# Kernel optimization log

Measured on AMD Instinct MI355X. Metric: run time of the kernel, lower is better.

## Reference

```python
"""One inference step (DEPTH layers) of a hybrid decoder with parallel head groups.

Each layer: adaLN-modulated sandwich-RMSNorm around (a) a token-mixing sub-layer whose
mixing width D_MODEL is split into two head groups fed by ONE combined input projection:
  * retention group (RetNet, 8 heads, multi-scale decay, rotary, chunkwise-recurrent)
  * chunked spatial-gating group (gMLP SGU, 8 channel groups, causal 128x128 W_s per group)
whose outputs are concatenated and sent through ONE output projection; and (b) a dense
squared-ReLU MLP. Same weights serve a prompt group and a sample group.

Inputs:
  x_prompt  (BATCH, SEQ, D_MODEL)          positions 0..SEQ-1
  x_sample  (DEC_BATCH, DEC_SEQ, D_MODEL)  positions PAST_LEN..PAST_LEN+DEC_SEQ-1
  state_ret (DEPTH, DEC_BATCH, RET_HEADS, RET_DK, RET_DV) retention state after PAST_LEN tokens
  c_prompt  (BATCH, D_MODEL), c_sample (DEC_BATCH, D_MODEL) conditioning vectors
  weights with a leading DEPTH axis.
Outputs (tuple):
  y_prompt          (BATCH, SEQ, D_MODEL)
  y_sample          (DEC_BATCH, DEC_SEQ, D_MODEL)
  state_ret_prompt  (DEPTH, BATCH, RET_HEADS, RET_DK, RET_DV)     retention state after SEQ tokens
  state_ret_sample  (DEPTH, DEC_BATCH, RET_HEADS, RET_DK, RET_DV) retention state after PAST_LEN+DEC_SEQ tokens
  sgu_v_sample      (DEPTH, DEC_BATCH, DEC_SEQ, SGU_WIDTH)        normalised v rows of the new 128-chunk
"""
import jax, jax.numpy as jnp
from jax import lax
import numpy as np

D_MODEL = 2048
BATCH = 4
SEQ = 2048
DEPTH = 1
DEC_BATCH = 128
DEC_SEQ = 8
PAST_LEN = 16384

RET_WIDTH = D_MODEL // 2
SGU_WIDTH = D_MODEL - RET_WIDTH
RET_HEADS = 8
RET_DK = RET_WIDTH // RET_HEADS
RET_DV = RET_WIDTH // RET_HEADS
SGU_GROUPS = 8
SGU_CH = SGU_WIDTH // SGU_GROUPS
CHUNK = 128
D_FF = 4 * D_MODEL
IN_WIDTH = 4 * RET_WIDTH + 2 * SGU_WIDTH
ROPE_THETA = 10000.0
EPS = 1e-6


def rmsnorm(x, g):
    xf = x.astype(jnp.float32)
    y = xf * lax.rsqrt(jnp.mean(xf * xf, axis=-1, keepdims=True) + EPS) * g.astype(jnp.float32)
    return y.astype(x.dtype)


def layernorm(x, g, b):
    xf = x.astype(jnp.float32)
    mu = jnp.mean(xf, axis=-1, keepdims=True)
    var = jnp.mean(jnp.square(xf - mu), axis=-1, keepdims=True)
    y = (xf - mu) * lax.rsqrt(var + EPS)
    if g is not None:
        y = y * g.astype(jnp.float32) + b.astype(jnp.float32)
    return y.astype(x.dtype)


def rotary(x, pos):
    d = x.shape[-1]
    inv = 1.0 / (ROPE_THETA ** (jnp.arange(0, d, 2, dtype=jnp.float32) / d))
    ang = pos.astype(jnp.float32)[:, None] * inv[None, :]
    cos = jnp.cos(ang)[None, :, None, :]
    sin = jnp.sin(ang)[None, :, None, :]
    xf = x.astype(jnp.float32)
    x1, x2 = xf[..., : d // 2], xf[..., d // 2:]
    return jnp.concatenate([x1 * cos - x2 * sin, x1 * sin + x2 * cos], axis=-1)


def retention(q, k, v, s0, clen):
    """Chunkwise-recurrent retention, exact per-token causal.
    q, k: (B, L, H, DK) f32; v: (B, L, H, DV); s0: (B, H, DK, DV) f32.
    o_n = q_n S_n with S_n = gamma S_{n-1} + k_n^T v_n."""
    B, L, H, _ = q.shape
    n = L // clen

    def chunks(t):
        return t.astype(jnp.float32).reshape(B, n, clen, H, t.shape[-1]).transpose(1, 0, 3, 2, 4)

    qc, kc, vc = chunks(q), chunks(k), chunks(v)
    lg = jnp.log(1.0 - jnp.power(2.0, -5.0 - jnp.arange(H, dtype=jnp.float32)))
    idx = jnp.arange(clen, dtype=jnp.float32)
    diff = idx[:, None] - idx[None, :]
    dmask = jnp.where(diff[None] >= 0, jnp.exp(jnp.maximum(diff, 0.0)[None] * lg[:, None, None]), 0.0)
    cross = jnp.exp((idx + 1.0)[None, :] * lg[:, None])
    sdec = jnp.exp((clen - 1.0 - idx)[None, :] * lg[:, None])
    cdec = jnp.exp(clen * lg)

    def step(S, inp):
        qb, kb, vb = inp
        scores = jnp.einsum('bhnd,bhmd->bhnm', qb, kb) * dmask[None]
        o = jnp.einsum('bhnm,bhme->bhne', scores, vb) \
            + jnp.einsum('bhnd,bhde->bhne', qb, S) * cross[None, :, :, None]
        S_new = S * cdec[None, :, None, None] \
            + jnp.einsum('bhmd,bhme->bhde', kb * sdec[None, :, :, None], vb)
        return S_new, o

    S, o = lax.scan(step, s0.astype(jnp.float32), (qc, kc, vc))
    o = o.transpose(1, 0, 3, 2, 4).reshape(B, L, H, vc.shape[-1])
    return o, S


def spatial_gate(vn, w_s, b_s, clen):
    """gMLP spatial gating inside 128-aligned chunks, causal (lower-triangular W_s).
    vn: (B, L, SGU_WIDTH); w_s: (G, CHUNK, CHUNK); b_s: (G, CHUNK)."""
    B, L, _ = vn.shape
    n = L // clen
    vr = vn.reshape(B, n, clen, SGU_GROUPS, SGU_CH)
    tri = jnp.tril(jnp.ones((clen, clen), dtype=w_s.dtype))
    w = w_s[:, :clen, :clen] * tri[None]
    s = jnp.einsum('gts,bnsgc->bntgc', w, vr) + b_s[:, :clen].T[None, None, :, :, None]
    return s.reshape(B, L, SGU_WIDTH)


def hybrid_layer(x, c, pos, s0, w_ada, b_ada, g_pre_mix, g_post_mix, g_pre_ffn, g_post_ffn,
                 w_in, w_s, b_s, ln_g, ln_b, w_o, w_ff1, w_ff2):
    B, L, _ = x.shape
    dt = x.dtype
    mod = (jax.nn.silu(c.astype(jnp.float32)) @ w_ada.astype(jnp.float32) + b_ada.astype(jnp.float32)).astype(dt)
    sh1, sc1, gt1, sh2, sc2, gt2 = jnp.split(mod[:, None, :], 6, axis=-1)

    h = rmsnorm(x, g_pre_mix) * (1 + sc1) + sh1
    z = h @ w_in
    q, k, v, g, u, vs = jnp.split(z, np.cumsum([RET_WIDTH] * 4 + [SGU_WIDTH])[:].tolist(), axis=-1)
    q = rotary(q.reshape(B, L, RET_HEADS, RET_DK), pos)
    k = rotary(k.reshape(B, L, RET_HEADS, RET_DK), pos) * (RET_DK ** -0.5)
    v = v.reshape(B, L, RET_HEADS, RET_DV)
    clen = min(CHUNK, L)
    o, S = retention(q, k, v, s0, clen)
    o = layernorm(o, None, None).astype(dt).reshape(B, L, RET_WIDTH)
    ret_out = jax.nn.silu(g) * o

    u = jax.nn.gelu(u)
    vn = layernorm(jax.nn.gelu(vs), ln_g, ln_b)
    sgu_out = u * spatial_gate(vn, w_s, b_s, clen)

    m = jnp.concatenate([ret_out, sgu_out], axis=-1) @ w_o
    x = x + gt1 * rmsnorm(m, g_post_mix)

    h2 = rmsnorm(x, g_pre_ffn) * (1 + sc2) + sh2
    f = jnp.square(jax.nn.relu(h2 @ w_ff1)) @ w_ff2
    x = x + gt2 * rmsnorm(f, g_post_ffn)
    return x, S, vn


def setup_inputs(seed: int = 0) -> dict:
    key = jax.random.key(seed)
    ks = jax.random.split(key, 24)
    f32 = jnp.float32
    nrm = lambda k, shape, s: jax.random.normal(k, shape, f32) * s
    return {
        "x_prompt": nrm(ks[0], (BATCH, SEQ, D_MODEL), 1.0),
        "x_sample": nrm(ks[1], (DEC_BATCH, DEC_SEQ, D_MODEL), 1.0),
        "state_ret": nrm(ks[2], (DEPTH, DEC_BATCH, RET_HEADS, RET_DK, RET_DV), 0.1),
        "c_prompt": nrm(ks[3], (BATCH, D_MODEL), 1.0),
        "c_sample": nrm(ks[4], (DEC_BATCH, D_MODEL), 1.0),
        "w_ada": nrm(ks[5], (DEPTH, D_MODEL, 6 * D_MODEL), D_MODEL ** -0.5),
        "b_ada": nrm(ks[6], (DEPTH, 6 * D_MODEL), 0.02),
        "g_pre_mix": 1.0 + nrm(ks[7], (DEPTH, D_MODEL), 0.02),
        "g_post_mix": 1.0 + nrm(ks[8], (DEPTH, D_MODEL), 0.02),
        "g_pre_ffn": 1.0 + nrm(ks[9], (DEPTH, D_MODEL), 0.02),
        "g_post_ffn": 1.0 + nrm(ks[10], (DEPTH, D_MODEL), 0.02),
        "w_in": nrm(ks[11], (DEPTH, D_MODEL, IN_WIDTH), D_MODEL ** -0.5),
        "w_s": nrm(ks[12], (DEPTH, SGU_GROUPS, CHUNK, CHUNK), 0.5 * CHUNK ** -0.5),
        "b_s": 1.0 + nrm(ks[13], (DEPTH, SGU_GROUPS, CHUNK), 0.02),
        "ln_g": 1.0 + nrm(ks[14], (DEPTH, SGU_WIDTH), 0.02),
        "ln_b": nrm(ks[15], (DEPTH, SGU_WIDTH), 0.02),
        "w_o": nrm(ks[16], (DEPTH, RET_WIDTH + SGU_WIDTH, D_MODEL), (RET_WIDTH + SGU_WIDTH) ** -0.5),
        "w_ff1": nrm(ks[17], (DEPTH, D_MODEL, D_FF), D_MODEL ** -0.5),
        "w_ff2": nrm(ks[18], (DEPTH, D_FF, D_MODEL), D_FF ** -0.5),
    }


def reference(x_prompt, x_sample, state_ret, c_prompt, c_sample, w_ada, b_ada, g_pre_mix,
              g_post_mix, g_pre_ffn, g_post_ffn, w_in, w_s, b_s, ln_g, ln_b, w_o, w_ff1, w_ff2):
    pos_prompt = jnp.arange(SEQ, dtype=jnp.int32)
    pos_sample = PAST_LEN + jnp.arange(DEC_SEQ, dtype=jnp.int32)
    yp, ys = x_prompt, x_sample
    sp_list, ss_list, vs_list = [], [], []
    for l in range(DEPTH):
        w = (w_ada[l], b_ada[l], g_pre_mix[l], g_post_mix[l], g_pre_ffn[l], g_post_ffn[l],
             w_in[l], w_s[l], b_s[l], ln_g[l], ln_b[l], w_o[l], w_ff1[l], w_ff2[l])
        s0_prompt = jnp.zeros((BATCH, RET_HEADS, RET_DK, RET_DV), jnp.float32)
        yp, sp, _ = hybrid_layer(yp, c_prompt, pos_prompt, s0_prompt, *w)
        ys, ss, vn_s = hybrid_layer(ys, c_sample, pos_sample, state_ret[l], *w)
        sp_list.append(sp)
        ss_list.append(ss)
        vs_list.append(vn_s)
    state_ret_prompt = jnp.stack(sp_list)
    state_ret_sample = jnp.stack(ss_list)
    sgu_v_sample = jnp.stack(vs_list)
    return (yp, ys, state_ret_prompt, state_ret_sample, sgu_v_sample)
```

## Files before the change

kernel.hip:

```cpp
#include <hip/hip_runtime.h>
#include <hip/hip_cooperative_groups.h>
#include <cstdio>
#include <cstdint>
namespace cg = cooperative_groups;

#ifndef MK_MULTI
#define MK_MULTI 0
#endif

#define LAS __attribute__((address_space(3)))
typedef unsigned short bf16;
typedef unsigned v4u __attribute__((ext_vector_type(4)));
typedef unsigned v2u __attribute__((ext_vector_type(2)));
typedef float f32x4 __attribute__((ext_vector_type(4)));
typedef float f32x2 __attribute__((ext_vector_type(2)));
typedef short bf16x8 __attribute__((ext_vector_type(8)));
typedef short s16x4 __attribute__((ext_vector_type(4)));

namespace pg8 {
typedef unsigned short bf16_t;
typedef unsigned u32x4 __attribute__((ext_vector_type(4)));
constexpr int BM = 256, BK = 64, HALF = 128, HTB = HALF * BK * 2, STAGE_BYTES = 8 * HTB, NXCD = 8, WGM = 8;

__host__ __device__ __forceinline__ int lds_byte(int r, int c) { const int st = (r >> 4) * 2 + (c >> 5), rr = r & 15, cc = c & 31, ob = rr * 64 + cc * 2; return st * 1024 + (ob ^ (((ob >> 9) & 1) << 5)); }
// ... 29 lines not shown
        if (ACT == 1) { if (sec == 3) return silu_(v); if (sec >= 4) return gelu_tanh_(v); return v; }
        if (ACT == 2) { const float r = v > 0.f ? v : 0.f; return r * r; }
        return v;
    }
    __device__ __forceinline__ void operator()(const f32x4 (&acc)[2][2][4][2], const Unit& u, int wr, int wc, int fr, int fq) const {
        const int kq = u.pn / nNr; const int row0 = u.pm * BM + wr * 64 + fr; const int colt = (u.pn - kq * nNr) * BM; const int sec = colt >> 10;
        const int col0 = colt + wc * 32 + 8 * fq; bf16_t* Ob = O + (kq == 0 ? (size_t)0 : kq == 1 ? st1 : kq == 2 ? st2 : st3);
#pragma unroll
        for (int ai = 0; ai < 2; ++ai)
#pragma unroll
            for (int m = 0; m < 4; ++m) { bf16_t* rowp = Ob + (size_t)(row0 + ai * HALF + m * 16) * ldc + col0;
#pragma unroll
                for (int bj = 0; bj < 2; ++bj) { f32x4 v0 = acc[ai][bj][m][0], v1 = acc[ai][bj][m][1];
                    if (ACT != 0) {
#pragma unroll
                        for (int e = 0; e < 4; ++e) { v0[e] = act(v0[e], sec); v1[e] = act(v1[e], sec); } }
                    u32x4 w; w.x = cvt_pk_bf16(v0[0], v0[1]); w.y = cvt_pk_bf16(v0[2], v0[3]); w.z = cvt_pk_bf16(v1[0], v1[1]); w.w = cvt_pk_bf16(v1[2], v1[3]);
                    *(u32x4*)(rowp + bj * HALF) = w; } }
    }
};

template <class Epi, class Sched, bool ALIGN_EPI = false, bool SP2 = false>
__device__ __forceinline__ void gemm_phase(LAS unsigned char* lds, const Gemm g, const Sched& S, const Epi& E) {
    const int tid = threadIdx.x, wid = __builtin_amdgcn_readfirstlane(tid >> 6), lane = tid & 63, wr = wid >> 2, wc = wid & 3, fr = lane & 15, fq = lane >> 4;
    const int K = g.K, nt = K / BK;
    unsigned voffA[2], voffB[2];
#pragma unroll
    for (int i = 0; i < 2; ++i) { int R, C; stage_rc(tid * 16 + i * 8192, R, C); const int Rb = Epi::PERM ? ((R & ~31) + perm32(R & 31)) : R;
        voffA[i] = (unsigned)(R * g.ld + C) * 2u; voffB[i] = (unsigned)(Rb * g.ld + C) * 2u; }
    const size_t kstep = (size_t)(BK * 2);
    const size_t hstep = (size_t)HALF * g.ld * 2;
    const size_t tstep = 2 * hstep;
    const unsigned ldsw = (unsigned)wid * 1024u;
    const int aoff = lds_byte(wr * 64 + fr, fq * 8), boff = lds_byte(wc * 32 + fr, fq * 8);
#define PG8_SA(b, h) (((b) * 2 + (h)) * HTB)
#define PG8_SB(b, h) ((4 + (b) * 2 + (h)) * HTB)
#define PG8_STAGE(bufoff, gbase, voff) do { _Pragma("unroll") for (int _i = 0; _i < 2; ++_i) \
        __builtin_amdgcn_global_load_lds((const unsigned*)((const char*)(gbase) + (voff)[_i]), (LAS unsigned*)(lds + (bufoff) + ldsw + _i * 8192), 16, 0, 0); } while (0)
#define PG8_LDA(dst, b, h) do { _Pragma("unroll") for (int m = 0; m < 4; ++m) _Pragma("unroll") for (int k = 0; k < 2; ++k) dst[m][k] = *(const LAS bf16x8*)(lds + PG8_SA(b, h) + aoff + m * 2048 + k * 1024); } while (0)
#define PG8_LDB(dst, b, h) do { _Pragma("unroll") for (int n = 0; n < 2; ++n) _Pragma("unroll") for (int k = 0; k < 2; ++k) dst[n][k] = *(const LAS bf16x8*)(lds + PG8_SB(b, h) + boff + n * 2048 + k * 1024); } while (0)
#define PG8_MMA(ai, bj, At, Bt) do { __builtin_amdgcn_s_setprio(1); _Pragma("unroll") for (int m = 0; m < 4; ++m) _Pragma("unroll") for (int n = 0; n < 2; ++n) _Pragma("unroll") for (int k = 0; k < 2; ++k) \
        acc[ai][bj][m][n] = __builtin_amdgcn_mfma_f32_16x16x32_bf16(Bt[n][k], At[m][k], acc[ai][bj][m][n], 0, 0, 0); __builtin_amdgcn_s_setprio(0); } while (0)
#define PG8_WAIT_V(n) asm volatile("s_waitcnt vmcnt(" #n ")" ::: "memory")
#define PG8_WAIT_L(n) asm volatile("s_waitcnt lgkmcnt(" #n ")" ::: "memory")
#define PG8_BAR __builtin_amdgcn_s_barrier()
#define PG8_SCHED __builtin_amdgcn_sched_barrier(0)
    Unit cur, nxt; int ui = 0;
    if (!S.next(0, cur)) return;
    f32x4 acc[2][2][4][2];
#pragma unroll
    for (int a = 0; a < 2; ++a)
#pragma unroll
        for (int b = 0; b < 2; ++b)
#pragma unroll
            for (int m = 0; m < 4; ++m)
#pragma unroll
                for (int n = 0; n < 2; ++n) acc[a][b][m][n] = (f32x4){0.f, 0.f, 0.f, 0.f};
    bf16x8 At[4][2], B0[2][2], B1[2][2];
    #define PG8_UA(u) ((const char*)g.A + (size_t)(u).pm * tstep + (size_t)((u).pn / g.nNr) * K * 2)
#define PG8_UB(u) ((const char*)g.Bt + (size_t)((u).pn % g.nNr) * tstep + (size_t)((u).pn / g.nNr) * K * 2)
    const char* cA = PG8_UA(cur); const char* cB = PG8_UB(cur);
    S.a_ready(cur);
    if constexpr (SP2) {
        PG8_STAGE(PG8_SB(0, 0), cB, voffB); PG8_STAGE(PG8_SB(0, 1), cB + hstep, voffB); PG8_STAGE(PG8_SA(0, 0), cA, voffA); PG8_STAGE(PG8_SA(0, 1), cA + hstep, voffA);
        if (wr == 1) PG8_BAR;
        PG8_WAIT_V(2); PG8_BAR;
        PG8_STAGE(PG8_SB(1, 0), cB + kstep, voffB); PG8_STAGE(PG8_SA(1, 0), cA + kstep, voffA); PG8_STAGE(PG8_SB(1, 1), cB + hstep + kstep, voffB);
        PG8_WAIT_V(6); PG8_BAR;
    } else {
        PG8_STAGE(PG8_SB(0, 0), cB, voffB); PG8_STAGE(PG8_SA(0, 0), cA, voffA); PG8_STAGE(PG8_SB(0, 1), cB + hstep, voffB); PG8_STAGE(PG8_SA(0, 1), cA + hstep, voffA);
        if (wr == 1) PG8_BAR;
        PG8_WAIT_V(4); PG8_BAR;
        PG8_STAGE(PG8_SB(1, 0), cB + kstep, voffB); PG8_STAGE(PG8_SA(1, 0), cA + kstep, voffA); PG8_STAGE(PG8_SB(1, 1), cB + hstep + kstep, voffB);
        PG8_WAIT_V(6); PG8_BAR;
    }
    for (;;) {
        const bool has_next = S.next(ui + 1, nxt);
        const char* nA = has_next ? PG8_UA(nxt) : cA; const char* nB = has_next ? PG8_UB(nxt) : cB;
        for (int t = 0; t < nt; t += 2) {
            const bool last = (t == nt - 2);
            const char* a1 = cA + (size_t)(t + 1) * kstep;
            const char* a2 = last ? nA : cA + (size_t)(t + 2) * kstep; const char* b2 = last ? nB : cB + (size_t)(t + 2) * kstep;
            const char* a3 = a2 + kstep; const char* b3 = b2 + kstep;
            if (last && has_next) S.a_ready(nxt);
            if constexpr (SP2) {
            PG8_LDB(B0, 0, 0); PG8_LDB(B1, 0, 1); PG8_SCHED; PG8_LDA(At, 0, 0); PG8_STAGE(PG8_SA(1, 1), a1 + hstep, voffA);
            PG8_WAIT_V(8); PG8_WAIT_L(0); PG8_BAR; PG8_MMA(0, 0, At, B0); PG8_MMA(0, 1, At, B1); PG8_BAR; PG8_SCHED;
            PG8_LDA(At, 0, 1); PG8_STAGE(PG8_SB(0, 0), b2, voffB); PG8_STAGE(PG8_SB(0, 1), b2 + hstep, voffB); PG8_STAGE(PG8_SA(0, 0), a2, voffA);
            PG8_WAIT_V(8); PG8_WAIT_L(0); PG8_BAR; PG8_MMA(1, 0, At, B0); PG8_MMA(1, 1, At, B1); PG8_BAR; PG8_SCHED;
            PG8_LDB(B0, 1, 0); PG8_LDB(B1, 1, 1); PG8_SCHED; PG8_LDA(At, 1, 0); PG8_STAGE(PG8_SA(0, 1), a2 + hstep, voffA);
            PG8_WAIT_V(8); PG8_WAIT_L(0); PG8_BAR; PG8_MMA(0, 0, At, B0); PG8_MMA(0, 1, At, B1); PG8_BAR; PG8_SCHED;
            PG8_LDA(At, 1, 1); PG8_STAGE(PG8_SB(1, 0), b3, voffB); PG8_STAGE(PG8_SB(1, 1), b3 + hstep, voffB); PG8_STAGE(PG8_SA(1, 0), a3, voffA);
            PG8_WAIT_V(8); PG8_WAIT_L(0); PG8_BAR; PG8_MMA(1, 0, At, B0); PG8_MMA(1, 1, At, B1); PG8_BAR; PG8_SCHED;
            } else {
            PG8_LDB(B0, 0, 0); PG8_SCHED; PG8_LDA(At, 0, 0); PG8_STAGE(PG8_SA(1, 1), a1 + hstep, voffA);
            PG8_WAIT_L(8); PG8_BAR; PG8_WAIT_L(0); PG8_MMA(0, 0, At, B0); PG8_BAR; PG8_SCHED;
            PG8_LDB(B1, 0, 1); PG8_STAGE(PG8_SB(0, 0), b2, voffB);
            PG8_BAR; PG8_WAIT_L(0); PG8_MMA(0, 1, At, B1); PG8_BAR;
            PG8_LDA(At, 0, 1); PG8_STAGE(PG8_SA(0, 0), a2, voffA);
            PG8_BAR; PG8_WAIT_L(0); PG8_MMA(1, 0, At, B0); PG8_BAR; PG8_SCHED;
            PG8_STAGE(PG8_SB(0, 1), b2 + hstep, voffB);
            PG8_WAIT_V(6); PG8_BAR; PG8_MMA(1, 1, At, B1); PG8_BAR;
            PG8_LDB(B0, 1, 0); PG8_SCHED; PG8_LDA(At, 1, 0); PG8_STAGE(PG8_SA(0, 1), a2 + hstep, voffA);
            PG8_WAIT_L(8); PG8_BAR; PG8_WAIT_L(0); PG8_MMA(0, 0, At, B0); PG8_BAR; PG8_SCHED;
            PG8_LDB(B1, 1, 1); PG8_STAGE(PG8_SB(1, 0), b3, voffB);
            PG8_BAR; PG8_WAIT_L(0); PG8_MMA(0, 1, At, B1); PG8_BAR;
            PG8_LDA(At, 1, 1); PG8_STAGE(PG8_SA(1, 0), a3, voffA);
            PG8_BAR; PG8_WAIT_L(0); PG8_MMA(1, 0, At, B0); PG8_BAR; PG8_SCHED;
            PG8_STAGE(PG8_SB(1, 1), b3 + hstep, voffB);
            PG8_WAIT_V(6); PG8_BAR; PG8_MMA(1, 1, At, B1); PG8_BAR;
            }
        }
        if constexpr (ALIGN_EPI) { if (wr == 0) PG8_BAR; }
        if constexpr (!Epi::AFTER_DRAIN) { E(acc, cur, wr, wc, fr, fq); S.done(cur); }
        if (!has_next) break;
#pragma unroll
        for (int a = 0; a < 2; ++a)
#pragma unroll
            for (int b = 0; b < 2; ++b)
#pragma unroll
                for (int m = 0; m < 4; ++m)
#pragma unroll
                    for (int n = 0; n < 2; ++n) acc[a][b][m][n] = (f32x4){0.f, 0.f, 0.f, 0.f};
        cur = nxt; cA = nA; cB = nB; ++ui;
        if constexpr (ALIGN_EPI) { if (wr == 1) PG8_BAR; }
    }
    PG8_WAIT_V(0);
    if constexpr (!ALIGN_EPI) { if (wr == 0) PG8_BAR; }
    PG8_BAR;
#undef PG8_UA
#undef PG8_UB
#undef PG8_SA
#undef PG8_SB
#undef PG8_STAGE
#undef PG8_LDA
#undef PG8_LDB
#undef PG8_MMA
#undef PG8_WAIT_V
#undef PG8_WAIT_L
#undef PG8_BAR
#undef PG8_SCHED
}
}

constexpr int NWAVES = 8, NTHREADS = 512;
constexpr int D = 2048, MP = 8192, MS = 1024, M = MP + MS, LP = 2048, LS = 8, BP = 4, BS = 128;
constexpr int INW = 6144, DFF = 8192, NH = 8, DK = 128, SGW = 1024, NMOD = 6 * D, NMODROWS = BP + BS;
constexpr int NCH = LP / 128;
constexpr int PAST = 16384;
constexpr float EPS = 1e-6f;
constexpr int ZQ = 0, ZK = 1024, ZV = 2048, ZG = 3072, ZU = 4096, ZVS = 5120;
constexpr size_t OUT_Y = 0, OUT_SP = (size_t)M * D, OUT_SS = OUT_SP + (size_t)BP * NH * DK * DK, OUT_VN = OUT_SS + (size_t)BS * NH * DK * DK;
constexpr size_t MiB = 1u << 20;
constexpr size_t WS_WIN = 1 * MiB, WS_WO = 25 * MiB, WS_W1 = 33 * MiB, WS_W2 = 65 * MiB, WS_MOD = 97 * MiB, WS_ROPE = 104 * MiB;
constexpr size_t WS_H = 106 * MiB, WS_CAT = 142 * MiB, WS_MB = 178 * MiB, WS_VN = 214 * MiB, WS_Z = 230 * MiB, WS_KV = 338 * MiB, WS_SPV = 370 * MiB;
constexpr size_t WS_F1 = 230 * MiB, WS_P3 = 386 * MiB, WS_END = 422 * MiB;
static_assert(WS_F1 + (size_t)M * DFF * 2 <= WS_P3, "f1 overlay");
static_assert(WS_Z + (size_t)M * INW * 2 <= WS_KV, "z");
constexpr int LDS_BYTES = 147456;
constexpr int RS = 272, TILE_B = 128 * RS;
static_assert(4 * TILE_B <= LDS_BYTES, "tiles");

struct Args { const float* in[19]; float* out; unsigned char* ws; int ph_lo, ph_hi; };

__device__ __forceinline__ unsigned pk2(float lo, float hi) { return pg8::cvt_pk_bf16(lo, hi); }
__device__ __forceinline__ float bf_lo(unsigned u) { return __uint_as_float(u << 16); }
__device__ __forceinline__ float bf_hi(unsigned u) { return __uint_as_float(u & 0xffff0000u); }
__device__ __forceinline__ float bf1(bf16 b) { return __uint_as_float(((unsigned)b) << 16); }
__device__ __forceinline__ bf16 f2bf(float f) { return (bf16)(pk2(f, 0.f) & 0xffffu); }
__device__ __forceinline__ float wave_sum(float v) {
#pragma unroll
    for (int o = 1; o < 64; o <<= 1) v += __shfl_xor(v, o);
    return v;
}
__device__ __forceinline__ float sum16(float v) { v += __shfl_xor(v, 1); v += __shfl_xor(v, 2); v += __shfl_xor(v, 4); v += __shfl_xor(v, 8); return v; }
__device__ __forceinline__ float log2gamma(int h) { return log2f(1.0f - exp2f(-5.0f - (float)h)); }
__device__ __forceinline__ int modrow(int m) { return m < MP ? (m >> 11) : BP + ((m - MP) >> 3); }

__device__ __forceinline__ bf16x8 ld_row(LAS unsigned char* tile, int r0, int k0, int lane) {
    return *(const LAS bf16x8*)(tile + (r0 + (lane & 15)) * RS + (k0 + 8 * (lane >> 4)) * 2);
}
__device__ __forceinline__ unsigned tr_base(LAS unsigned char* tile, int c0, int lane) {
    const int g = lane >> 4, i = lane & 15, q = i >> 2, p = i & 3;
    return (unsigned)(uintptr_t)(tile + (8 * g + q) * RS + (c0 + 4 * p) * 2);
}
__device__ __forceinline__ bf16x8 ld_tr(unsigned base, const int OFF) {
    s16x4 lo, hi;
    asm volatile("ds_read_b64_tr_b16 %0, %2 offset:%3\n\tds_read_b64_tr_b16 %1, %2 offset:%4\n\ts_waitcnt lgkmcnt(0)" : "=&v"(lo), "=&v"(hi) : "v"(base), "n"(OFF), "n"(OFF + 4 * RS) : "memory");
    return __builtin_shufflevector(lo, hi, 0, 1, 2, 3, 4, 5, 6, 7);
}
static_assert(4 * RS == 1088, "tr offset");
#define MFMA16(a, b, c) __builtin_amdgcn_mfma_f32_16x16x32_bf16((a), (b), (c), 0, 0, 0)

__device__ __forceinline__ void stage_copy(LAS unsigned char* tile, const bf16* src, size_t stride, int tid) {
#pragma unroll
    for (int it = 0; it < 4; ++it) { const int idx = tid + NTHREADS * it, r = idx >> 4, ch = idx & 15;
        *(LAS v4u*)(tile + r * RS + 16 * ch) = *(const v4u*)(src + (size_t)r * stride + 8 * ch); }
}
template <bool SDEC>
__device__ __forceinline__ void stage_rot(LAS unsigned char* tile, const bf16* src  , const float* rope  , float scale, float l2g, int tid) {
#pragma unroll
    for (int it = 0; it < 2; ++it) {
        const int idx = tid + NTHREADS * it, r = idx >> 3, ch = idx & 7;
        const bf16* s = src + (size_t)r * INW + 8 * ch;
        const v4u x1 = *(const v4u*)s, x2 = *(const v4u*)(s + 64);
        const f32x4* cs = (const f32x4*)(rope + ((size_t)r * 64 + 8 * ch) * 2);
        const float rs = SDEC ? scale * exp2f((float)(127 - r) * l2g) : scale;
        v4u o1, o2;
#pragma unroll
        for (int e = 0; e < 4; ++e) {
            const f32x4 c = cs[e];
            const float a0 = bf_lo(x1[e]), a1 = bf_hi(x1[e]), b0 = bf_lo(x2[e]), b1 = bf_hi(x2[e]);
            o1[e] = pk2((a0 * c[0] - b0 * c[1]) * rs, (a1 * c[2] - b1 * c[3]) * rs);
            o2[e] = pk2((a0 * c[1] + b0 * c[0]) * rs, (a1 * c[3] + b1 * c[2]) * rs);
        }
        *(LAS v4u*)(tile + r * RS + 16 * ch) = o1;
        *(LAS v4u*)(tile + r * RS + 128 + 16 * ch) = o2;
    }
}

__device__ __forceinline__ void p0_transpose_item(const float* W, int K, int N, bf16* WT, LAS float* scr, int item, int lane) {
    const int nblk = N / 32, kb = item / nblk, nb = item % nblk, k0 = 64 * kb, n0 = 32 * nb;
    float tv[32];
#pragma unroll
    for (int i = 0; i < 32; ++i) tv[i] = W[(size_t)(k0 + 2 * i + (lane >> 5)) * N + n0 + (lane & 31)];
#pragma unroll
    for (int i = 0; i < 32; ++i) scr[(2 * i + (lane >> 5)) * 33 + (lane & 31)] = tv[i];
    asm volatile("s_waitcnt lgkmcnt(0)" ::: "memory");
    const int c = lane & 7;
#pragma unroll
    for (int j = 0; j < 4; ++j) { const int n = (lane >> 3) + 8 * j; const LAS float* s = scr + (8 * c) * 33 + n;
        v4u o; o.x = pk2(s[0 * 33], s[1 * 33]); o.y = pk2(s[2 * 33], s[3 * 33]); o.z = pk2(s[4 * 33], s[5 * 33]); o.w = pk2(s[6 * 33], s[7 * 33]);
        *(v4u*)(WT + (size_t)(n0 + n) * K + k0 + 8 * c) = o; }
    asm volatile("s_waitcnt lgkmcnt(0)" ::: "memory");
}

__device__ __forceinline__ void p0_mod_slab(const Args& a, LAS unsigned char* lds, int slab, int tid, int wave, int lane) {
    const float* cp = a.in[3]; const float* cs = a.in[4]; const float* wada = a.in[5]; const float* bada = a.in[6];
    float* mod = (float*)(a.ws + WS_MOD);
    LAS float* red = (LAS float*)(lds + 67584);
    const int n0 = slab * 64, j = lane & 15, kq = lane >> 4;
    f32x4 acc[9][4];
#pragma unroll
    for (int mt = 0; mt < 9; ++mt)
#pragma unroll
        for (int jj = 0; jj < 4; ++jj) acc[mt][jj] = (f32x4){0.f, 0.f, 0.f, 0.f};
    for (int ks = 0; ks < 8; ++ks) {
        const int k0 = 256 * wave + 32 * ks + 8 * kq;
        f32x4 wv[8];
#pragma unroll
        for (int i = 0; i < 8; ++i) wv[i] = *(const f32x4*)(wada + (size_t)(k0 + i) * NMOD + n0 + 4 * j);
        bf16x8 bop[4];
#pragma unroll
        for (int jj = 0; jj < 4; ++jj) { v4u w; w.x = pk2(wv[0][jj], wv[1][jj]); w.y = pk2(wv[2][jj], wv[3][jj]); w.z = pk2(wv[4][jj], wv[5][jj]); w.w = pk2(wv[6][jj], wv[7][jj]); bop[jj] = __builtin_bit_cast(bf16x8, w); }
#pragma unroll
        for (int mt = 0; mt < 9; ++mt) {
            int r = 16 * mt + j; r = r < NMODROWS ? r : NMODROWS - 1;
            const float* crow = r < BP ? cp + (size_t)r * D : cs + (size_t)(r - BP) * D;
            const f32x4 c0 = *(const f32x4*)(crow + k0), c1 = *(const f32x4*)(crow + k0 + 4);
            v4u w; w.x = pk2(pg8::silu_(c0[0]), pg8::silu_(c0[1])); w.y = pk2(pg8::silu_(c0[2]), pg8::silu_(c0[3]));
            w.z = pk2(pg8::silu_(c1[0]), pg8::silu_(c1[1])); w.w = pk2(pg8::silu_(c1[2]), pg8::silu_(c1[3]));
            const bf16x8 aop = __builtin_bit_cast(bf16x8, w);
#pragma unroll
            for (int jj = 0; jj < 4; ++jj) acc[mt][jj] = MFMA16(aop, bop[jj], acc[mt][jj]);
        }
    }
    for (int w = 0; w < 8; ++w) {
        if (wave == w) {
#pragma unroll
            for (int mt = 0; mt < 9; ++mt)
#pragma unroll
                for (int r = 0; r < 4; ++r) {
                    LAS f32x4* p = (LAS f32x4*)(red + (16 * mt + 4 * kq + r) * 64 + 4 * j);
                    f32x4 v = (f32x4){acc[mt][0][r], acc[mt][1][r], acc[mt][2][r], acc[mt][3][r]};
                    if (w) v += *p;
                    *p = v;
                }
        }
        __syncthreads();
    }
    for (int idx = tid; idx < NMODROWS * 64; idx += NTHREADS) { const int row = idx >> 6, col = idx & 63; mod[(size_t)row * NMOD + n0 + col] = red[idx] + bada[n0 + col]; }
    __syncthreads();
}

__device__ __forceinline__ void p0_prologue(const Args& a, LAS unsigned char* lds, int G, int bid, int tid, int wave, int lane) {
    for (int slab = bid; slab < NMOD / 64; slab += G) p0_mod_slab(a, lds, slab, tid, wave, lane);
    {
        float* rope = (float*)(a.ws + WS_ROPE);
        for (int idx = bid * NTHREADS + tid; idx < (LP + LS) * 64; idx += G * NTHREADS) {
            const int p = idx >> 6, jf = idx & 63; const int pos = p < LP ? p : PAST + (p - LP);
            const double inv = exp2(-(double)jf * (13.287712379549449 / 64.0));
            const double ang = (double)pos * inv;
            const double n = rint(ang * 0.15915494309189535);
            double r = fma(-n, 6.283185307179586, ang); r = fma(-n, 2.4492935982947064e-16, r);
            rope[2 * idx] = (float)cos(r); rope[2 * idx + 1] = (float)sin(r);
        }
    }
    LAS float* scr = (LAS float*)(lds + wave * 8448);
    const int gw = bid * NWAVES + wave, NGW = G * NWAVES;
    constexpr int I_IN = (D / 64) * (INW / 32);
    for (int it = gw; it < I_IN; it += NGW) p0_transpose_item(a.in[11], D, INW, (bf16*)(a.ws + WS_WIN), scr, it, lane);
}
__device__ __forceinline__ void late_transposes(const Args& a, LAS unsigned char* lds, int nb, int ib, int wave, int lane) {
    LAS float* scr = (LAS float*)(lds + wave * 8448);
    const int gw = ib * NWAVES + wave, NGW = nb * NWAVES;
    constexpr int I_O = (D / 64) * (D / 32), I_1 = (D / 64) * (DFF / 32), I_2 = (DFF / 64) * (D / 32);
    for (int it = gw; it < I_O + I_1 + I_2; it += NGW) {
        int r = it;
        if (r < I_O) { p0_transpose_item(a.in[16], D, D, (bf16*)(a.ws + WS_WO), scr, r, lane); continue; } r -= I_O;
        if (r < I_1) { p0_transpose_item(a.in[17], D, DFF, (bf16*)(a.ws + WS_W1), scr, r, lane); continue; } r -= I_1;
        p0_transpose_item(a.in[18], DFF, D, (bf16*)(a.ws + WS_W2), scr, r, lane);
    }
}

__device__ __forceinline__ const float* xrow(const Args& a, int m) { return m < MP ? a.in[0] + (size_t)m * D : a.in[1] + (size_t)(m - MP) * D; }

// ... 167 lines not shown
                    sn += k0[0] * vs[0] + k0[1] * vs[1] + k0[2] * vs[2] + k0[3] * vs[3] + k1[0] * vs[4] + k1[1] * vs[5] + k1[2] * vs[6] + k1[3] * vs[7];
                    S1[(size_t)d * DK] = sn; }
            }
            float su[8], sq[8];
#pragma unroll
            for (int n = 0; n < 8; ++n) { float o = oa[n] * exp2f((float)(n + 1) * l2g);
#pragma unroll
                for (int m = 0; m < 8; ++m) if (m <= n) o += scl[n * 8 + m] * v[m];
                oa[n] = o; su[n] = wave_sum(o); sq[n] = wave_sum(o * o); }
            if (lane == 0) {
#pragma unroll
                for (int n = 0; n < 8; ++n) { part[wave * 16 + n] = su[n]; part[wave * 16 + 8 + n] = sq[n]; } }
            __syncthreads();
#pragma unroll
            for (int n = 0; n < 8; ++n) { const float s1 = su[n] + part[(wave ^ 1) * 16 + n], s2 = sq[n] + part[(wave ^ 1) * 16 + 8 + n];
                const float mean = s1 * (1.0f / DK); float var = s2 * (1.0f / DK) - mean * mean; var = var > 0.f ? var : 0.f;
                const float on = (oa[n] - mean) * (1.0f / sqrtf(var + EPS));
                const float g = bf1(Z[(row0 + n) * INW + ZG + h * DK + e]);
                CAT[(row0 + n) * D + h * DK + e] = f2bf(on * g); }
            __syncthreads();
        }
    }
    for (int m = bid * NWAVES + wave; m < MP; m += G * NWAVES) {
        float o[2][8]; vn_row(Z + (size_t)m * INW, lng, lnb, lane, o);
#pragma unroll
        for (int jj = 0; jj < 2; ++jj) { v4u w;
#pragma unroll
            for (int e = 0; e < 4; ++e) w[e] = pk2(o[jj][2 * e], o[jj][2 * e + 1]);
            *(v4u*)(VN + (size_t)m * SGW + 8 * (lane + 64 * jj)) = w; }
    }
}

__device__ __forceinline__ void p4_scan(const Args& a, int G, int bid, int tid) {
    const float* KV = (const float*)(a.ws + WS_KV); bf16* SPV = (bf16*)(a.ws + WS_SPV);
    for (int idx = bid * NTHREADS + tid; idx < BP * NH * DK * DK; idx += G * NTHREADS) {
        const int bh = idx >> 14, de = idx & 16383, h = bh & 7; const float cdec = exp2f(128.0f * log2gamma(h));
        float kv[NCH];
#pragma unroll
        for (int c = 0; c < NCH; ++c) kv[c] = KV[((size_t)bh * NCH + c) * (DK * DK) + de];
        float S = 0.f;
#pragma unroll
        for (int c = 0; c < NCH; ++c) { SPV[((size_t)bh * NCH + c) * (DK * DK) + de] = f2bf(S); S = S * cdec + kv[c]; }
        a.out[OUT_SP + idx] = S;
    }
}

__device__ __forceinline__ void p5_phase(const Args& a, LAS unsigned char* lds, int G, int bid, int tid, int wave, int lane) {
    const bf16* Z = (const bf16*)(a.ws + WS_Z); const float* rope = (const float*)(a.ws + WS_ROPE);
    const bf16* SPV = (const bf16*)(a.ws + WS_SPV); bf16* CAT = (bf16*)(a.ws + WS_CAT); const bf16* VN = (const bf16*)(a.ws + WS_VN);
    const int j = lane & 15, rq = lane >> 4;
    LAS unsigned char* t0 = lds; LAS unsigned char* t1 = lds + TILE_B; LAS unsigned char* t2 = lds + 2 * TILE_B; LAS unsigned char* t3 = lds + 3 * TILE_B;
    constexpr int NT_R = BP * NH * NCH, NT_S = BP * NCH * 8;
    const int kmax = (16 * wave + 15) >> 5;
    for (int T = bid; T < NT_R + NT_S; T += G) {
        if (T < NT_R) {
            const int c = T % NCH, h = (T / NCH) % NH, b = T / (NCH * NH);
            const size_t row0 = (size_t)b * LP + c * 128; const float l2g = log2gamma(h);
            stage_rot<false>(t0, Z + row0 * INW + ZQ + h * DK, rope + (size_t)(c * 128) * 128, 1.0f, l2g, tid);
            stage_rot<false>(t1, Z + row0 * INW + ZK + h * DK, rope + (size_t)(c * 128) * 128, 0.08838834764831845f, l2g, tid);
            stage_copy(t2, Z + row0 * INW + ZV + h * DK, INW, tid);
            stage_copy(t3, SPV + (size_t)T * (DK * DK), DK, tid);
            __syncthreads();
            f32x4 s[8];
#pragma unroll
            for (int nt = 0; nt < 8; ++nt) s[nt] = (f32x4){0.f, 0.f, 0.f, 0.f};
#pragma unroll
            for (int ks = 0; ks < 4; ++ks) { const bf16x8 aop = ld_row(t0, 16 * wave, 32 * ks, lane);
#pragma unroll
                for (int nt = 0; nt < 8; ++nt) if (nt <= wave) { const bf16x8 bop = ld_row(t1, 16 * nt, 32 * ks, lane); s[nt] = MFMA16(aop, bop, s[nt]); } }
            __syncthreads();
#pragma unroll
            for (int nt = 0; nt < 8; ++nt)
#pragma unroll
                for (int r = 0; r < 4; ++r) { const int n = 16 * wave + 4 * rq + r, mc = 16 * nt + j, dl = n - mc;
                    const float p = dl >= 0 ? s[nt][r] * exp2f((float)dl * l2g) : 0.f;
                    *(LAS bf16*)(t1 + n * RS + mc * 2) = f2bf(p); }
            asm volatile("s_waitcnt lgkmcnt(0)" ::: "memory");
            f32x4 o[8], o2[8];
            const unsigned trB_t2 = tr_base(t2, 0, lane), trB_t3 = tr_base(t3, 0, lane);
#pragma unroll
            for (int nt = 0; nt < 8; ++nt) { o[nt] = (f32x4){0.f, 0.f, 0.f, 0.f}; o2[nt] = (f32x4){0.f, 0.f, 0.f, 0.f}; }
#pragma unroll
            for (int ks = 0; ks < 4; ++ks) if (ks <= kmax) { const bf16x8 aop = ld_row(t1, 16 * wave, 32 * ks, lane);
#pragma unroll
                for (int nt = 0; nt < 8; ++nt) { const bf16x8 bop = ld_tr(trB_t2, ks * (32 * RS) + nt * 32); o[nt] = MFMA16(aop, bop, o[nt]); } }
#pragma unroll
            for (int ks = 0; ks < 4; ++ks) { const bf16x8 aop = ld_row(t0, 16 * wave, 32 * ks, lane);
#pragma unroll
                for (int nt = 0; nt < 8; ++nt) { const bf16x8 bop = ld_tr(trB_t3, ks * (32 * RS) + nt * 32); o2[nt] = MFMA16(aop, bop, o2[nt]); } }
#pragma unroll
            for (int r = 0; r < 4; ++r) { const int n = 16 * wave + 4 * rq + r; const float cr = exp2f((float)(n + 1) * l2g); float sm = 0.f;
#pragma unroll
                for (int nt = 0; nt < 8; ++nt) { o[nt][r] += o2[nt][r] * cr; sm += o[nt][r]; }
                const float mean = sum16(sm) * (1.0f / DK); float q = 0.f;
#pragma unroll
                for (int nt = 0; nt < 8; ++nt) { o[nt][r] -= mean; q += o[nt][r] * o[nt][r]; }
                const float rstd = 1.0f / sqrtf(sum16(q) * (1.0f / DK) + EPS);
#pragma unroll
                for (int nt = 0; nt < 8; ++nt) *(LAS bf16*)(t0 + n * RS + (16 * nt + j) * 2) = f2bf(o[nt][r] * rstd); }
            asm volatile("s_waitcnt lgkmcnt(0)" ::: "memory");
#pragma unroll
            for (int it = 0; it < 4; ++it) { const int idx = lane + 64 * it, rr = idx >> 4, ch = idx & 15; const size_t row = row0 + 16 * wave + rr;
                const v4u on = *(const LAS v4u*)(t0 + (16 * wave + rr) * RS + 16 * ch); const v4u g = *(const v4u*)(Z + row * INW + ZG + h * DK + 8 * ch); v4u w;
#pragma unroll
                for (int e = 0; e < 4; ++e) w[e] = pk2(bf_lo(on[e]) * bf_lo(g[e]), bf_hi(on[e]) * bf_hi(g[e]));
                *(v4u*)(CAT + row * D + h * DK + 8 * ch) = w; }
            __syncthreads();
        } else {
            const int T2 = T - NT_R; const int g = T2 & 7, c = (T2 >> 3) % NCH, b = T2 / (8 * NCH);
            const size_t row0 = (size_t)b * LP + c * 128; const float* W = a.in[12] + (size_t)g * 16384; const float* bs_ = a.in[13] + g * 128;
#pragma unroll
            for (int it = 0; it < 8; ++it) { const int idx = tid + NTHREADS * it, t = idx >> 5, s4 = (idx & 31) * 4;
                const f32x4 w = *(const f32x4*)(W + t * 128 + s4); v2u p;
                p.x = pk2(s4 <= t ? w[0] : 0.f, s4 + 1 <= t ? w[1] : 0.f); p.y = pk2(s4 + 2 <= t ? w[2] : 0.f, s4 + 3 <= t ? w[3] : 0.f);
                *(LAS v2u*)(t0 + t * RS + s4 * 2) = p; }
            stage_copy(t1, VN + row0 * SGW + g * 128, SGW, tid);
            __syncthreads();
            f32x4 acc[8];
            const unsigned trB_t1 = tr_base(t1, 0, lane);
#pragma unroll
            for (int nt = 0; nt < 8; ++nt) acc[nt] = (f32x4){0.f, 0.f, 0.f, 0.f};
#pragma unroll
            for (int ks = 0; ks < 4; ++ks) if (ks <= kmax) { const bf16x8 aop = ld_row(t0, 16 * wave, 32 * ks, lane);
#pragma unroll
                for (int nt = 0; nt < 8; ++nt) { const bf16x8 bop = ld_tr(trB_t1, ks * (32 * RS) + nt * 32); acc[nt] = MFMA16(aop, bop, acc[nt]); } }
#pragma unroll
            for (int r = 0; r < 4; ++r) { const int t = 16 * wave + 4 * rq + r; const float bias = bs_[t];
#pragma unroll
                for (int nt = 0; nt < 8; ++nt) *(LAS bf16*)(t0 + t * RS + (16 * nt + j) * 2) = f2bf(acc[nt][r] + bias); }
            asm volatile("s_waitcnt lgkmcnt(0)" ::: "memory");
#pragma unroll
            for (int it = 0; it < 4; ++it) { const int idx = lane + 64 * it, rr = idx >> 4, ch = idx & 15; const size_t row = row0 + 16 * wave + rr;
                const v4u sv = *(const LAS v4u*)(t0 + (16 * wave + rr) * RS + 16 * ch); const v4u u = *(const v4u*)(Z + row * INW + ZU + g * 128 + 8 * ch); v4u w;
#pragma unroll
                for (int e = 0; e < 4; ++e) w[e] = pk2(bf_lo(sv[e]) * bf_lo(u[e]), bf_hi(sv[e]) * bf_hi(u[e]));
                *(v4u*)(CAT + row * D + SGW + g * 128 + 8 * ch) = w; }
            __syncthreads();
        }
    }
}

constexpr int NPHASE = 11;
__global__ void __launch_bounds__(NTHREADS, 2) fwd_megakernel(Args a) {
    extern __shared__ __attribute__((aligned(16))) unsigned char lds_raw[];
    LAS unsigned char* lds = (LAS unsigned char*)lds_raw;
    cg::grid_group grid = cg::this_grid();
    const int tid = threadIdx.x, lane = tid & 63, wave = __builtin_amdgcn_readfirstlane(tid >> 6);
    const int G = gridDim.x, bid = blockIdx.x;
    const int lo = a.ph_lo, hi = a.ph_hi;
#ifndef PHMASK
#define PHMASK 0x7ff
#endif
#define IN(k) (((PHMASK >> (k)) & 1) && lo <= (k) && (k) < hi)
#define SEAM(k) do { if (IN(k) && IN((k) + 1)) grid.sync(); } while (0)
    unsigned char* ws = a.ws;
    if (IN(0)) p0_prologue(a, lds, G, bid, tid, wave, lane);
    SEAM(0);
    if (IN(1)) p1_rows(a, G, bid, wave, lane);
    SEAM(1);
    if (IN(2)) { pg8::Gemm g{(const bf16*)(ws + WS_H), (const bf16*)(ws + WS_WIN), M, INW, D, D, INW / 256}; pg8::StaticOrder S; S.init(M, INW, G, bid);
        pg8::EpiBf16<1> E{(bf16*)(ws + WS_Z), INW, INW / 256, 0, 0, 0}; pg8::gemm_phase<pg8::EpiBf16<1>, pg8::StaticOrder, true, true>(lds, g, S, E);
        const int nun = (M / 256) * (INW / 256), rem = nun % G;
        if (rem == 0) late_transposes(a, lds, G, bid, wave, lane); else if (bid >= rem) late_transposes(a, lds, G - rem, bid - rem, wave, lane); }
    SEAM(2);
    if (IN(3)) p3_phase(a, lds, G, bid, tid, wave, lane);
    SEAM(3);
    if (IN(4)) p4_scan(a, G, bid, tid);
    SEAM(4);
    if (IN(5)) p5_phase(a, lds, G, bid, tid, wave, lane);
    SEAM(5);
    if (IN(6)) { pg8::Gemm g{(const bf16*)(ws + WS_CAT), (const bf16*)(ws + WS_WO), M, D, D / 2, D, D / 256}; pg8::StaticOrder S; S.init(M, 2 * D, G, bid);
        pg8::EpiBf16<0> E{(bf16*)(ws + WS_MB), D, D / 256, (WS_Z - WS_MB) / 2, 0, 0}; pg8::gemm_phase<pg8::EpiBf16<0>, pg8::StaticOrder, true, true>(lds, g, S, E); }
    SEAM(6);
    if (IN(7)) p7_rows(a, G, bid, wave, lane);
    SEAM(7);
    if (IN(8)) { pg8::Gemm g{(const bf16*)(ws + WS_H), (const bf16*)(ws + WS_W1), M, DFF, D, D, DFF / 256}; pg8::StaticOrder S; S.init(M, DFF, G, bid);
        pg8::EpiBf16<2> E{(bf16*)(ws + WS_F1), DFF, DFF / 256, 0, 0, 0}; pg8::gemm_phase<pg8::EpiBf16<2>, pg8::StaticOrder, true, true>(lds, g, S, E); }
    SEAM(8);
    if (IN(9)) { pg8::Gemm g{(const bf16*)(ws + WS_F1), (const bf16*)(ws + WS_W2), M, D, DFF / 4, DFF, D / 256}; pg8::StaticOrder S; S.init(M, 4 * D, G, bid);
        pg8::EpiBf16<0> E{(bf16*)(ws + WS_MB), D, D / 256, (size_t)0 - (WS_MB - WS_CAT) / 2, (size_t)0 - (WS_MB - WS_H) / 2, (WS_P3 - WS_MB) / 2}; pg8::gemm_phase<pg8::EpiBf16<0>, pg8::StaticOrder, true, true>(lds, g, S, E); }
    SEAM(9);
    if (IN(10)) p10_rows(a, G, bid, wave, lane);
#undef IN
#undef SEAM
}

extern "C" void kernel_launch(void* const* d_in, const int* in_sizes, int n_in, void* d_out, int out_size, void* d_ws, size_t ws_size, hipStream_t stream) {
    static int grid = 0;
    if (grid == 0) {
        if (n_in != 19 || ws_size < WS_END) { fprintf(stderr, "kernel_launch: unexpected n_in %d / ws_size %zu\n", n_in, ws_size); grid = -1; return; }
        int dev = 0, cus = 0, per_cu = 0;
        hipGetDevice(&dev); hipDeviceGetAttribute(&cus, hipDeviceAttributeMultiprocessorCount, dev);
        if (hipFuncSetAttribute((const void*)fwd_megakernel, hipFuncAttributeMaxDynamicSharedMemorySize, LDS_BYTES) != hipSuccess) { fprintf(stderr, "kernel_launch: hipFuncSetAttribute failed\n"); grid = -1; return; }
        if (hipOccupancyMaxActiveBlocksPerMultiprocessor(&per_cu, (const void*)fwd_megakernel, NTHREADS, LDS_BYTES) != hipSuccess || per_cu < 1) { fprintf(stderr, "kernel_launch: occupancy query says %d\n", per_cu); per_cu = 1; }
        (void)hipGetLastError();
        grid = cus;
        fprintf(stderr, "kernel_launch: cus %d per_cu %d grid %d\n", cus, per_cu, grid);
    }
    if (grid < 0) return;
    Args a{};
    for (int i = 0; i < 19; ++i) a.in[i] = (const float*)d_in[i];
    a.out = (float*)d_out; a.ws = (unsigned char*)d_ws;
#if MK_MULTI
    for (int p = 0; p < NPHASE; ++p) { a.ph_lo = p; a.ph_hi = p + 1; void* args[] = {&a};
        hipError_t e = hipLaunchCooperativeKernel((const void*)fwd_megakernel, dim3(grid), dim3(NTHREADS), args, LDS_BYTES, stream);
        if (e != hipSuccess) { fprintf(stderr, "launch %d failed: %s\n", p, hipGetErrorString(e)); break; } }
#else
    a.ph_lo = 0; a.ph_hi = NPHASE; void* args[] = {&a};
    hipError_t e = hipLaunchCooperativeKernel((const void*)fwd_megakernel, dim3(grid), dim3(NTHREADS), args, LDS_BYTES, stream);
    if (e != hipSuccess) fprintf(stderr, "cooperative launch failed: %s (grid %d)\n", hipGetErrorString(e), grid);
#endif
}
```

Before: 1.458 ms.

## Replace cooperative grid.sync with hierarchical per-XCD atomic barrier

Swaps the cooperative-groups grid.sync between megakernel phases for a custom two-level barrier. Blocks first arrive on a per-XCD counter, and one representative per XCD then arrives on a top-level counter, with generation words for the release. The aim is to cut cross-die atomic traffic and barrier latency at each of the ten phase seams. It adds a hipMemsetAsync of the control words on every launch and relies on LDS-cached block counts and timeout-guarded spin loops, which risks correctness problems if the memory ordering is wrong.

```diff
diff --git a/kernel.hip b/kernel.hip
--- a/kernel.hip
+++ b/kernel.hip
@@ -205,16 +205,86 @@
 constexpr int ZQ = 0, ZK = 1024, ZV = 2048, ZG = 3072, ZU = 4096, ZVS = 5120;
 constexpr size_t OUT_Y = 0, OUT_SP = (size_t)M * D, OUT_SS = OUT_SP + (size_t)BP * NH * DK * DK, OUT_VN = OUT_SS + (size_t)BS * NH * DK * DK;
 constexpr size_t MiB = 1u << 20;
+constexpr size_t WS_CTL = 0, CTL_ZERO_BYTES = 16384;
 constexpr size_t WS_WIN = 1 * MiB, WS_WO = 25 * MiB, WS_W1 = 33 * MiB, WS_W2 = 65 * MiB, WS_MOD = 97 * MiB, WS_ROPE = 104 * MiB;
 constexpr size_t WS_H = 106 * MiB, WS_CAT = 142 * MiB, WS_MB = 178 * MiB, WS_VN = 214 * MiB, WS_Z = 230 * MiB, WS_KV = 338 * MiB, WS_SPV = 370 * MiB;
 constexpr size_t WS_F1 = 230 * MiB, WS_P3 = 386 * MiB, WS_END = 422 * MiB;
 static_assert(WS_F1 + (size_t)M * DFF * 2 <= WS_P3, "f1 overlay");
 static_assert(WS_Z + (size_t)M * INW * 2 <= WS_KV, "z");
-constexpr int LDS_BYTES = 147456;
+constexpr int LDS_BYTES = 147456, MISC_OFF = 147456 - 64;
 constexpr int RS = 272, TILE_B = 128 * RS;
 static_assert(4 * TILE_B <= LDS_BYTES, "tiles");
 
 struct Args { const float* in[19]; float* out; unsigned char* ws; int ph_lo, ph_hi; };
+
+#define XB_TMO      128
+#define XB_XCNT(j)  (256  + 64 * (j))
+#define XB_XSUB(j)  (1280 + 64 * (j))
+#define XB_XGEN(j)  (2304 + 64 * (j))
+#define XB_TOP      3328
+#define XB_TOPGEN   3392
+#define XCD_BAR_WORDS 3456
+#define XB_SPIN_CAP (1u << 18)
+
+__device__ __forceinline__ unsigned xb_ld(unsigned* p)              { return __hip_atomic_load(p, __ATOMIC_RELAXED, __HIP_MEMORY_SCOPE_AGENT); }
+__device__ __forceinline__ unsigned xb_add(unsigned* p, unsigned v) { return __hip_atomic_fetch_add(p, v, __ATOMIC_RELAXED, __HIP_MEMORY_SCOPE_AGENT); }
+__device__ __forceinline__ unsigned xb_xcc_id() { return (unsigned)__builtin_amdgcn_s_getreg((3 << 11) | 20) & 0xFu; }
+#define XB_SPIN(cond, bar) do { unsigned _sp = 0; while (cond) { __builtin_amdgcn_s_sleep(1); \
+    if ((++_sp & 255u) == 0u) { if (xb_ld(&(bar)[XB_TMO])) break; if (_sp > XB_SPIN_CAP) { atomicAdd(&(bar)[XB_TMO], 1u); break; } } } } while (0)
+
+struct XcdBarrier {
+    unsigned* bar; unsigned x;
+    volatile LAS unsigned* st;
+};
+
+__device__ __forceinline__ XcdBarrier xcd_barrier_post(unsigned* bar, volatile LAS unsigned* st) {
+    XcdBarrier b; b.bar = bar; b.x = xb_xcc_id(); b.st = st;
+    if (threadIdx.x == 0) (void)xb_add(&bar[XB_XCNT(b.x)], 1u);
+    return b;
+}
+__device__ __forceinline__ void xcd_barrier_complete(unsigned* bar, unsigned x, unsigned& nloc, unsigned& nx) {
+    const unsigned G = gridDim.x * gridDim.y * gridDim.z;
+    unsigned sum, cnt, mine, sp = 0u;
+    for (;;) {
+        sum = 0u; cnt = 0u; mine = 0u;
+#pragma unroll
+        for (unsigned j = 0; j < 16; ++j) { const unsigned c = xb_ld(&bar[XB_XCNT(j)]); sum += c; cnt += (c > 0u) ? 1u : 0u; mine = (j == x) ? c : mine; }
+        if (sum == G) break;
+        __builtin_amdgcn_s_sleep(1);
+        if ((++sp & 255u) == 0u) { if (xb_ld(&bar[XB_TMO])) break; if (sp > XB_SPIN_CAP) { atomicAdd(&bar[XB_TMO], 1u); break; } }
+    }
+    nloc = mine > 0u ? mine : 1u; nx = cnt > 0u ? cnt : 1u;
+}
+
+__device__ __forceinline__ void xcd_barrier(const XcdBarrier& b) {
+    asm volatile("s_waitcnt vmcnt(0)" ::: "memory");
+    __syncthreads();
+    if (threadIdx.x == 0) {
+        unsigned* bar = b.bar;
+        __builtin_amdgcn_s_waitcnt(0);
+        unsigned nloc = b.st[0], nx = b.st[1];
+        if (nloc == 0u) { xcd_barrier_complete(bar, b.x, nloc, nx); b.st[0] = nloc; b.st[1] = nx; }
+        const unsigned old = xb_add(&bar[XB_XSUB(b.x)], 1u);
+        const unsigned gen = old / nloc;
+        if (old + 1u == (gen + 1u) * nloc) {
+            __builtin_amdgcn_fence(__ATOMIC_RELEASE, "agent");
+            asm volatile("s_waitcnt vmcnt(0)" ::: "memory");
+            const unsigned og = xb_add(&bar[XB_TOP], 1u);
+            const unsigned tg = og / nx;
+            if (og + 1u == (tg + 1u) * nx) xb_add(&bar[XB_TOPGEN], 1u);
+            else XB_SPIN(xb_ld(&bar[XB_TOPGEN]) == tg, bar);
+            __builtin_amdgcn_fence(__ATOMIC_ACQUIRE, "agent");
+            xb_add(&bar[XB_XGEN(b.x)], 1u);
+            asm volatile("s_waitcnt vmcnt(0)" ::: "memory");
+        } else {
+            XB_SPIN(xb_ld(&bar[XB_XGEN(b.x)]) == gen, bar);
+            __builtin_amdgcn_fence(__ATOMIC_ACQUIRE, "agent");
+            asm volatile("s_waitcnt vmcnt(0)" ::: "memory");
+        }
+    }
+    __syncthreads();
+}
+
 
 __device__ __forceinline__ unsigned pk2(float lo, float hi) { return pg8::cvt_pk_bf16(lo, hi); }
 __device__ __forceinline__ float bf_lo(unsigned u) { return __uint_as_float(u << 16); }
@@ -688,7 +758,12 @@
 #define PHMASK 0x7ff
 #endif
 #define IN(k) (((PHMASK >> (k)) & 1) && lo <= (k) && (k) < hi)
-#define SEAM(k) do { if (IN(k) && IN((k) + 1)) grid.sync(); } while (0)
+#define SEAM(k) do { if (IN(k) && IN((k) + 1)) xcd_barrier(bar); } while (0)
+    if (lo < 0) grid.sync();
+    volatile LAS unsigned* misc = (volatile LAS unsigned*)(lds + MISC_OFF);
+    if (tid < 16) misc[tid] = 0u;
+    __syncthreads();
+    XcdBarrier bar = xcd_barrier_post((unsigned*)(a.ws + WS_CTL), misc);
     unsigned char* ws = a.ws;
     if (IN(0)) p0_prologue(a, lds, G, bid, tid, wave, lane);
     SEAM(0);
@@ -734,6 +809,7 @@
         fprintf(stderr, "kernel_launch: cus %d per_cu %d grid %d\n", cus, per_cu, grid);
     }
     if (grid < 0) return;
+    if (hipMemsetAsync((char*)d_ws + WS_CTL, 0, CTL_ZERO_BYTES, stream) != hipSuccess) { fprintf(stderr, "kernel_launch: memset failed\n"); return; }
     Args a{};
     for (int i = 0; i < 19; ++i) a.in[i] = (const float*)d_in[i];
     a.out = (float*)d_out; a.ws = (unsigned char*)d_ws;
```

After: 1.228 ms. 1.19x faster.
